# Optimization experiments

Measured on AMD Instinct MI355X. Metric: run time of the kernel, lower is better.

Reference implementation:

```python
import math
import jax, jax.numpy as jnp
from jax import lax

D_MODEL = 1024
BATCH = 8
SEQ = 2048
DEPTH = 1
DEC_BATCH = 32
DEC_SEQ = 8
PAST_LEN = 8192

HEAD_DIM = 64
N_ATT_HEADS = 8
ATT_BRANCHES = ((128, 1), (512, 4), (2048, 16))
MAX_WINDOW = 2048
ROPE_THETA = 500000.0
ROPE_DIM = HEAD_DIM // 4
N_RET_HEADS = 4
RET_QK_DIM = 64
RET_V_DIM = 128
RET_THETA = 10000.0
RET_CHUNK = 128
ATT_WIDTH = N_ATT_HEADS * HEAD_DIM
RET_QK_WIDTH = N_RET_HEADS * RET_QK_DIM
RET_V_WIDTH = N_RET_HEADS * RET_V_DIM
MIX_WIDTH = ATT_WIDTH + RET_V_WIDTH
IN_WIDTH = 3 * ATT_WIDTH + 2 * RET_QK_WIDTH + 2 * RET_V_WIDTH
D_FF = 4 * D_MODEL
EPS = 1e-6


F32 = jnp.float32


def _rms(x):
    x32 = x.astype(F32)
    return (x32 * lax.rsqrt(jnp.mean(x32 * x32, axis=-1, keepdims=True) + EPS)).astype(x.dtype)


def _adaln(c, w, b, n):
    mod = jnp.dot(jax.nn.silu(c), w) + b
    return jnp.split(mod[:, None, :], n, axis=-1)


def _partial_rope(x, pos):
    half = ROPE_DIM // 2
    inv = ROPE_THETA ** (-jnp.arange(0, ROPE_DIM, 2, dtype=F32) / ROPE_DIM)
    ang = pos.astype(F32)[:, None] * inv[None, :]
    cos = jnp.cos(ang)[None, :, None, :]
    sin = jnp.sin(ang)[None, :, None, :]
    x32 = x.astype(F32)
    x1 = x32[..., :half]
    x2 = x32[..., half:ROPE_DIM]
    out = jnp.concatenate([x1 * cos - x2 * sin, x2 * cos + x1 * sin, x32[..., ROPE_DIM:]], axis=-1)
    return out.astype(x.dtype)


def _ret_rotate(x, pos):
    inv = RET_THETA ** (-jnp.linspace(0.0, 1.0, RET_QK_DIM // 2, dtype=F32))
    ang = pos.astype(F32)[:, None] * inv[None, :]
    cos = jnp.cos(ang)[None, :, None, :]
    sin = jnp.sin(ang)[None, :, None, :]
    xr = x.astype(F32).reshape(x.shape[:-1] + (RET_QK_DIM // 2, 2))
    x1, x2 = xr[..., 0], xr[..., 1]
    return jnp.stack([x1 * cos - x2 * sin, x2 * cos + x1 * sin], axis=-1).reshape(x.shape)


def _project(z, w_in, pos):
    B, T, _ = z.shape
    p = jnp.dot(z, w_in)
    o1 = ATT_WIDTH
    o2 = o1 + ATT_WIDTH
    o3 = o2 + ATT_WIDTH
    o4 = o3 + RET_QK_WIDTH
    o5 = o4 + RET_QK_WIDTH
    o6 = o5 + RET_V_WIDTH
    qa, ka, va, qr, kr, vr, gr = jnp.split(p, [o1, o2, o3, o4, o5, o6], axis=-1)
    qa = _partial_rope(qa.reshape(B, T, N_ATT_HEADS, HEAD_DIM), pos)
    ka = _partial_rope(ka.reshape(B, T, N_ATT_HEADS, HEAD_DIM), pos)
    va = va.reshape(B, T, N_ATT_HEADS, HEAD_DIM)
    qr = _ret_rotate(qr.reshape(B, T, N_RET_HEADS, RET_QK_DIM), pos)
    kr = _ret_rotate(kr.reshape(B, T, N_RET_HEADS, RET_QK_DIM), pos) * (RET_QK_DIM ** -0.5)
    vr = vr.reshape(B, T, N_RET_HEADS, RET_V_DIM).astype(F32)
    return qa, ka, va, qr, kr, vr, gr


def _masked_softmax(s, valid):
    s = jnp.where(valid, s, -jnp.inf)
    m = jnp.max(s, axis=-1, keepdims=True)
    p = jnp.exp(s - m)
    l = jnp.sum(p, axis=-1, keepdims=True)
    return p / l, (m + jnp.log(l))[..., 0]


def _dilated_branch_prompt(q, k, v, window, dil):
    B, S, H, Dh = q.shape
    n = window // dil
    M = S // dil
    nb = -(-M // n)
    pad = nb * n - M

    def blocks(t):
        t = t.reshape(B, M, dil, H, Dh).transpose(0, 2, 1, 3, 4)
        t = jnp.pad(t, ((0, 0), (0, 0), (0, pad), (0, 0), (0, 0)))
        return t.reshape(B, dil, nb, n, H, Dh)

    def with_prev(t):
        prev = jnp.pad(t, ((0, 0), (0, 0), (1, 0), (0, 0), (0, 0), (0, 0)))[:, :, :nb]
        return jnp.concatenate([prev, t], axis=3)

    qb = blocks(q)
    kw = with_prev(blocks(k))
    vw = with_prev(blocks(v))
    s = jnp.einsum('brcqhd,brckhd->brchqk', qb, kw).astype(F32) * (HEAD_DIM ** -0.5)
    qi = jnp.arange(n)[:, None]
    kj = jnp.arange(2 * n)[None, :]
    dist = qi + n - kj
    kg = jnp.arange(nb)[:, None, None] * n - n + kj[None]
    valid = (dist[None] >= 0) & (dist[None] <= n) & (kg >= 0)
    p, lse = _masked_softmax(s, valid[None, None, :, None])
    o = jnp.einsum('brchqk,brckhd->brcqhd', p, vw.astype(F32))
    o = o.reshape(B, dil, nb * n, H, Dh)[:, :, :M].transpose(0, 2, 1, 3, 4).reshape(B, S, H, Dh)
    lse = lse.transpose(0, 1, 2, 4, 3).reshape(B, dil, nb * n, H)[:, :, :M]
    lse = lse.transpose(0, 2, 1, 3).reshape(B, S, H)
    return o, lse


def _dilated_branch_sample(q, k_all, v_all, L, window, dil):
    T = q.shape[1]
    n = window // dil
    idx = L + jnp.arange(T)[:, None] - dil * jnp.arange(n + 1)[None, :]
    valid = idx >= 0
    idxc = jnp.maximum(idx, 0)
    kg = k_all[:, idxc]
    vg = v_all[:, idxc]
    s = jnp.einsum('bqhd,bqkhd->bhqk', q, kg).astype(F32) * (HEAD_DIM ** -0.5)
    p, lse = _masked_softmax(s, valid[None, None])
    o = jnp.einsum('bhqk,bqkhd->bqhd', p, vg.astype(F32))
    return o, lse.transpose(0, 2, 1)


def _combine(outs, lses):
    w = jax.nn.softmax(jnp.stack(lses, axis=0), axis=0)
    return jnp.sum(w[..., None] * jnp.stack(outs, axis=0), axis=0)


def _retention(q, k, v, state0):
    B, T, H, dk = q.shape
    dv = v.shape[-1]
    chunk = math.gcd(T, RET_CHUNK)
    nc = T // chunk
    log_g = jnp.log1p(-jnp.exp2(-5.0 - jnp.arange(H, dtype=F32)))
    i = jnp.arange(chunk, dtype=F32)
    rel = i[:, None] - i[None, :]
    dmask = jnp.where(rel[None] >= 0, jnp.exp(jnp.maximum(rel, 0.0)[None] * log_g[:, None, None]), 0.0)
    qc = q.reshape(B, nc, chunk, H, dk)
    kc = k.reshape(B, nc, chunk, H, dk)
    vc = v.reshape(B, nc, chunk, H, dv)
    s = jnp.einsum('bnqhd,bnkhd->bnhqk', qc, kc) * dmask
    inner = jnp.einsum('bnhqk,bnkhe->bnqhe', s, vc)
    d_in = jnp.exp((chunk - 1.0 - i)[:, None] * log_g[None, :])
    d_out = jnp.exp((i + 1.0)[:, None] * log_g[None, :])
    kv = jnp.einsum('bnkhd,bnkhe->nbhde', kc * d_in[:, :, None], vc)
    g_chunk = jnp.exp(chunk * log_g)[None, :, None, None]

    def step(st, kv_c):
        return g_chunk * st + kv_c, st

    s_final, s_prev = lax.scan(step, state0, kv)
    cross = jnp.einsum('bnqhd,nbhde->bnqhe', qc * d_out[:, :, None], s_prev)
    return (inner + cross).reshape(B, T, H, dv), s_final


def _ret_out(o, g, gain):
    B, T = o.shape[:2]
    mu = jnp.mean(o, axis=-1, keepdims=True)
    var = jnp.mean(jnp.square(o - mu), axis=-1, keepdims=True)
    on = ((o - mu) * lax.rsqrt(var + EPS)).reshape(B, T, RET_V_WIDTH) * gain
    return jax.nn.silu(g.astype(F32)) * on


def _mlp(z, w1, w2):
    return jnp.dot(jnp.square(jax.nn.relu(jnp.dot(z, w1))), w2)


def _prompt_layer(x, c, w_ada, b_ada, w_in, ret_gain, w_out, w_ff1, w_ff2):
    B, S, _ = x.shape
    pos = jnp.arange(S, dtype=jnp.int32)
    sh_a, sc_a, g_a, sh_f, sc_f, g_f = _adaln(c, w_ada, b_ada, 6)
    z = _rms(x) * (1 + sc_a) + sh_a
    qa, ka, va, qr, kr, vr, gr = _project(z, w_in, pos)
    outs, lses = [], []
    for window, dil in ATT_BRANCHES:
        o, lse = _dilated_branch_prompt(qa, ka, va, window, dil)
        outs.append(o)
        lses.append(lse)
    att = _combine(outs, lses).reshape(B, S, ATT_WIDTH)
    state0 = jnp.zeros((B, N_RET_HEADS, RET_QK_DIM, RET_V_DIM), F32)
    ret, state = _retention(qr, kr, vr, state0)
    mix = jnp.concatenate([att, _ret_out(ret, gr, ret_gain)], axis=-1).astype(x.dtype)
    x = x + g_a * jnp.dot(mix, w_out)
    x = x + g_f * _mlp(_rms(x) * (1 + sc_f) + sh_f, w_ff1, w_ff2)
    keep = min(MAX_WINDOW, S)
    return x, ka[:, S - keep:], va[:, S - keep:], state


def _sample_layer(x, c, ck, cv, st, w_ada, b_ada, w_in, ret_gain, w_out, w_ff1, w_ff2):
    DB, T, _ = x.shape
    L = ck.shape[1]
    pos = PAST_LEN + jnp.arange(T, dtype=jnp.int32)
    sh_a, sc_a, g_a, sh_f, sc_f, g_f = _adaln(c, w_ada, b_ada, 6)
    z = _rms(x) * (1 + sc_a) + sh_a
    qa, ka, va, qr, kr, vr, gr = _project(z, w_in, pos)
    k_all = jnp.concatenate([ck.astype(ka.dtype), ka], axis=1)
    v_all = jnp.concatenate([cv.astype(va.dtype), va], axis=1)
    outs, lses = [], []
    for window, dil in ATT_BRANCHES:
        o, lse = _dilated_branch_sample(qa, k_all, v_all, L, window, dil)
        outs.append(o)
        lses.append(lse)
    att = _combine(outs, lses).reshape(DB, T, ATT_WIDTH)
    ret, state = _retention(qr, kr, vr, st.astype(F32))
    mix = jnp.concatenate([att, _ret_out(ret, gr, ret_gain)], axis=-1).astype(x.dtype)
    x = x + g_a * jnp.dot(mix, w_out)
    x = x + g_f * _mlp(_rms(x) * (1 + sc_f) + sh_f, w_ff1, w_ff2)
    return x, ka, va, state


def _final_norm(x, c, w, b):
    sh, sc = _adaln(c, w, b, 2)
    return _rms(x) * (1 + sc) + sh


def setup_inputs(seed: int = 0) -> dict:
    key = jax.random.key(seed)
    ks = jax.random.split(key, 16)
    cache_len = min(MAX_WINDOW, PAST_LEN)

    def nrm(k, shape, s):
        return jax.random.normal(k, shape, F32) * s

    return {
        'x_prompt': nrm(ks[0], (BATCH, SEQ, D_MODEL), 1.0),
        'x_sample': nrm(ks[1], (DEC_BATCH, DEC_SEQ, D_MODEL), 1.0),
        'c_prompt': nrm(ks[2], (BATCH, D_MODEL), 1.0),
        'c_sample': nrm(ks[3], (DEC_BATCH, D_MODEL), 1.0),
        'cache_k': nrm(ks[4], (DEPTH, DEC_BATCH, cache_len, N_ATT_HEADS, HEAD_DIM), 1.0),
        'cache_v': nrm(ks[5], (DEPTH, DEC_BATCH, cache_len, N_ATT_HEADS, HEAD_DIM), 1.0),
        'state_ret': nrm(ks[6], (DEPTH, DEC_BATCH, N_RET_HEADS, RET_QK_DIM, RET_V_DIM), 1.0),
        'w_ada': nrm(ks[7], (DEPTH, D_MODEL, 6 * D_MODEL), 0.5 * D_MODEL ** -0.5),
        'b_ada': nrm(ks[8], (DEPTH, 6 * D_MODEL), 0.02),
        'w_in': nrm(ks[9], (DEPTH, D_MODEL, IN_WIDTH), D_MODEL ** -0.5),
        'ret_gain': 1.0 + nrm(ks[10], (DEPTH, RET_V_WIDTH), 0.02),
        'w_out': nrm(ks[11], (DEPTH, MIX_WIDTH, D_MODEL), MIX_WIDTH ** -0.5),
        'w_ff1': nrm(ks[12], (DEPTH, D_MODEL, D_FF), D_MODEL ** -0.5),
        'w_ff2': nrm(ks[13], (DEPTH, D_FF, D_MODEL), D_FF ** -0.5),
        'w_ada_f': nrm(ks[14], (D_MODEL, 2 * D_MODEL), 0.5 * D_MODEL ** -0.5),
        'b_ada_f': nrm(ks[15], (2 * D_MODEL,), 0.02),
    }


def reference(x_prompt, x_sample, c_prompt, c_sample, cache_k, cache_v, state_ret,
              w_ada, b_ada, w_in, ret_gain, w_out, w_ff1, w_ff2, w_ada_f, b_ada_f):
    xp, xs = x_prompt, x_sample
    kp_l, vp_l, sp_l, ks_l, vs_l, ss_l = [], [], [], [], [], []
    for l in range(DEPTH):
        xp, kp, vp, sp = _prompt_layer(xp, c_prompt, w_ada[l], b_ada[l], w_in[l], ret_gain[l],
                                       w_out[l], w_ff1[l], w_ff2[l])
        xs, ksn, vsn, ssn = _sample_layer(xs, c_sample, cache_k[l], cache_v[l], state_ret[l],
                                          w_ada[l], b_ada[l], w_in[l], ret_gain[l],
                                          w_out[l], w_ff1[l], w_ff2[l])
        kp_l.append(kp)
        vp_l.append(vp)
        sp_l.append(sp)
        ks_l.append(ksn)
        vs_l.append(vsn)
# ... rest of the reference not shown
```

## Files before the change

kernel.hip:

```cpp
#include <hip/hip_runtime.h>
#include <hip/hip_cooperative_groups.h>
#include <cstdio>
#include <cstdint>
namespace cg = cooperative_groups;

#ifndef MK_USE_CG
#define MK_USE_CG 0
#endif
#ifndef MK_MULTI
#define MK_MULTI 0
#endif

#define LAS __attribute__((address_space(3)))
#define GAS __attribute__((address_space(1)))
typedef unsigned short bf16_t;
typedef short bf16x8 __attribute__((ext_vector_type(8)));
typedef short s16x4 __attribute__((ext_vector_type(4)));
typedef float f32x2 __attribute__((ext_vector_type(2)));
typedef float f32x4 __attribute__((ext_vector_type(4)));
typedef float f32x16 __attribute__((ext_vector_type(16)));
typedef unsigned u32x2 __attribute__((ext_vector_type(2)));
typedef unsigned u32x4 __attribute__((ext_vector_type(4)));
typedef __bf16 bf16x2_t __attribute__((ext_vector_type(2)));

// ... 117 lines not shown
    if constexpr (SP2) {
        PG8_STAGE(PG8_SB(0, 0), cB, voffB); PG8_STAGE(PG8_SB(0, 1), cB + hstep, voffB); PG8_STAGE(PG8_SA(0, 0), cA, voffA); PG8_STAGE(PG8_SA(0, 1), cA + hstep, voffA);
        if (wr == 1) PG8_BAR;
        PG8_WAIT_V(2); PG8_BAR;
        PG8_STAGE(PG8_SB(1, 0), cB + kstep, voffB); PG8_STAGE(PG8_SA(1, 0), cA + kstep, voffA); PG8_STAGE(PG8_SB(1, 1), cB + hstep + kstep, voffB);
        PG8_WAIT_V(6); PG8_BAR;
    } else {
        PG8_STAGE(PG8_SB(0, 0), cB, voffB); PG8_STAGE(PG8_SA(0, 0), cA, voffA); PG8_STAGE(PG8_SB(0, 1), cB + hstep, voffB); PG8_STAGE(PG8_SA(0, 1), cA + hstep, voffA);
        if (wr == 1) PG8_BAR;
        PG8_WAIT_V(4); PG8_BAR;
        PG8_STAGE(PG8_SB(1, 0), cB + kstep, voffB); PG8_STAGE(PG8_SA(1, 0), cA + kstep, voffA); PG8_STAGE(PG8_SB(1, 1), cB + hstep + kstep, voffB);
        PG8_WAIT_V(6); PG8_BAR;
    }
    for (;;) {
        const bool has_next = S.next(ui + 1, nxt);
        const char* nA = has_next ? (const char*)g.A + (size_t)nxt.pm * tstep : cA; const char* nB = has_next ? (const char*)g.Bt + (size_t)nxt.pn * tstep : cB;
        for (int t = 0; t < nt; t += 2) {
            const bool last = (t == nt - 2);
            const char* a1 = cA + (size_t)(t + 1) * kstep;
            const char* a2 = last ? nA : cA + (size_t)(t + 2) * kstep; const char* b2 = last ? nB : cB + (size_t)(t + 2) * kstep;
            const char* a3 = a2 + kstep; const char* b3 = b2 + kstep;
            if (last && has_next) S.a_ready(nxt);
            if constexpr (SP2) {
            PG8_LDB(B0, 0, 0); PG8_LDB(B1, 0, 1); PG8_SCHED; PG8_LDA(At, 0, 0); PG8_STAGE(PG8_SA(1, 1), a1 + hstep, voffA);
            PG8_WAIT_V(8); PG8_WAIT_L(0); PG8_BAR; PG8_MMA(0, 0, At, B0); PG8_MMA(0, 1, At, B1); PG8_BAR; PG8_SCHED;
            PG8_LDA(At, 0, 1); PG8_STAGE(PG8_SB(0, 0), b2, voffB); PG8_STAGE(PG8_SB(0, 1), b2 + hstep, voffB); PG8_STAGE(PG8_SA(0, 0), a2, voffA);
            PG8_WAIT_V(8); PG8_WAIT_L(0); PG8_BAR; PG8_MMA(1, 0, At, B0); PG8_MMA(1, 1, At, B1); PG8_BAR; PG8_SCHED;
            PG8_LDB(B0, 1, 0); PG8_LDB(B1, 1, 1); PG8_SCHED; PG8_LDA(At, 1, 0); PG8_STAGE(PG8_SA(0, 1), a2 + hstep, voffA);
            PG8_WAIT_V(8); PG8_WAIT_L(0); PG8_BAR; PG8_MMA(0, 0, At, B0); PG8_MMA(0, 1, At, B1); PG8_BAR; PG8_SCHED;
            PG8_LDA(At, 1, 1); PG8_STAGE(PG8_SB(1, 0), b3, voffB); PG8_STAGE(PG8_SB(1, 1), b3 + hstep, voffB); PG8_STAGE(PG8_SA(1, 0), a3, voffA);
            PG8_WAIT_V(8); PG8_WAIT_L(0); PG8_BAR; PG8_MMA(1, 0, At, B0); PG8_MMA(1, 1, At, B1); PG8_BAR; PG8_SCHED;
            } else {
            PG8_LDB(B0, 0, 0); PG8_SCHED; PG8_LDA(At, 0, 0); PG8_STAGE(PG8_SA(1, 1), a1 + hstep, voffA);
            PG8_WAIT_L(8); PG8_BAR; PG8_WAIT_L(0); PG8_MMA(0, 0, At, B0); PG8_BAR; PG8_SCHED;
            PG8_LDB(B1, 0, 1); PG8_STAGE(PG8_SB(0, 0), b2, voffB);
            PG8_BAR; PG8_WAIT_L(0); PG8_MMA(0, 1, At, B1); PG8_BAR;
            PG8_LDA(At, 0, 1); PG8_STAGE(PG8_SA(0, 0), a2, voffA);
            PG8_BAR; PG8_WAIT_L(0); PG8_MMA(1, 0, At, B0); PG8_BAR; PG8_SCHED;
            PG8_STAGE(PG8_SB(0, 1), b2 + hstep, voffB);
            PG8_WAIT_V(6); PG8_BAR; PG8_MMA(1, 1, At, B1); PG8_BAR;
            PG8_LDB(B0, 1, 0); PG8_SCHED; PG8_LDA(At, 1, 0); PG8_STAGE(PG8_SA(0, 1), a2 + hstep, voffA);
            PG8_WAIT_L(8); PG8_BAR; PG8_WAIT_L(0); PG8_MMA(0, 0, At, B0); PG8_BAR; PG8_SCHED;
            PG8_LDB(B1, 1, 1); PG8_STAGE(PG8_SB(1, 0), b3, voffB);
            PG8_BAR; PG8_WAIT_L(0); PG8_MMA(0, 1, At, B1); PG8_BAR;
            PG8_LDA(At, 1, 1); PG8_STAGE(PG8_SA(1, 0), a3, voffA);
            PG8_BAR; PG8_WAIT_L(0); PG8_MMA(1, 0, At, B0); PG8_BAR; PG8_SCHED;
            PG8_STAGE(PG8_SB(1, 1), b3 + hstep, voffB);
            PG8_WAIT_V(6); PG8_BAR; PG8_MMA(1, 1, At, B1); PG8_BAR;
            }
        }
        if constexpr (ALIGN_EPI) { if (wr == 0) PG8_BAR; }
        E(acc, cur, wr, wc, fr, fq); S.done(cur);
        if (!has_next) break;
#pragma unroll
        for (int a = 0; a < 2; ++a)
#pragma unroll
            for (int b = 0; b < 2; ++b)
#pragma unroll
                for (int m = 0; m < 4; ++m)
#pragma unroll
                    for (int n = 0; n < 2; ++n) acc[a][b][m][n] = (f32x4){0.f, 0.f, 0.f, 0.f};
        cur = nxt; cA = nA; cB = nB; ++ui;
        if constexpr (ALIGN_EPI) { if (wr == 1) PG8_BAR; }
    }
    PG8_WAIT_V(0);
    if constexpr (!ALIGN_EPI) { if (wr == 0) PG8_BAR; }
    PG8_BAR;
#undef PG8_SA
#undef PG8_SB
#undef PG8_STAGE
#undef PG8_LDA
#undef PG8_LDB
#undef PG8_MMA
#undef PG8_WAIT_V
#undef PG8_WAIT_L
#undef PG8_BAR
#undef PG8_SCHED
}


struct EpiInProj {
    static constexpr bool PERM = false;
    bf16_t *QA, *KA, *VA, *QR, *KR, *VR, *GR; float* out; const f32x2* tabr; const f32x2* tabt;
    template <int TY> __device__ __forceinline__ void run(const f32x4 (&acc)[2][2][4][2], const Unit& u, int wr, int wc, int fr, int fq) const {
        const int cb = (TY <= 2 || TY >= 5) ? (u.pn & 1) * 256 : 0;
#pragma unroll
        for (int ai = 0; ai < 2; ++ai)
#pragma unroll
            for (int m = 0; m < 4; ++m) {
                const int r = u.pm * BM + ai * HALF + wr * 64 + m * 16 + fr;
                const int tp = row_tab(r);
#pragma unroll
                for (int bj = 0; bj < 2; ++bj)
#pragma unroll
                    for (int n = 0; n < 2; ++n) {
                        const int col = cb + bj * HALF + wc * 32 + n * 16 + fq * 4;
                        f32x4 v = acc[ai][bj][m][n];
                        if constexpr (TY == 0 || TY == 1) {
                            if (n == 0 && (wc & 1) == 0) {
                                const f32x2* tb = tabr + tp * 8 + (fq & 1) * 4;
#pragma unroll
                                for (int e = 0; e < 4; ++e) { const float pv = __shfl_xor(v[e], 32); const f32x2 cs = tb[e];
                                    v[e] = (fq < 2) ? (v[e] * cs.x - pv * cs.y) : (v[e] * cs.x + pv * cs.y); }
                            }
                            if constexpr (TY == 0) v = v * QSCALE;
                        }
                        if constexpr (TY == 3 || TY == 4) {
                            const f32x2* tb = tabt + tp * 32 + ((col & 63) >> 1);
                            const f32x2 c0 = tb[0], c1 = tb[1];
                            const float a0 = v[0] * c0.x - v[1] * c0.y, a1 = v[1] * c0.x + v[0] * c0.y, a2 = v[2] * c1.x - v[3] * c1.y, a3 = v[3] * c1.x + v[2] * c1.y;
                            v = (f32x4){a0, a1, a2, a3};
                            if constexpr (TY == 4) v = v * 0.125f;
                        }
                        if constexpr (TY == 6) {
#pragma unroll
                            for (int e = 0; e < 4; ++e) v[e] = v[e] / (1.0f + __builtin_amdgcn_exp2f(-1.4426950408889634f * v[e]));
                        }
                        if constexpr (TY == 1 || TY == 2) {
                            float* o = out + (TY == 1 ? (r < MP ? OFF_KP : OFF_KS) : (r < MP ? OFF_VP : OFF_VS)) + (size_t)(r < MP ? r : r - MP) * 512 + col;
                            *(f32x4*)o = v;
                        }
                        bf16_t* dst; int ld;
                        if constexpr (TY == 0) { dst = QA; ld = 512; } else if constexpr (TY == 1) { dst = KA; ld = 512; } else if constexpr (TY == 2) { dst = VA; ld = 512; }
                        else if constexpr (TY == 3) { dst = QR; ld = 256; } else if constexpr (TY == 4) { dst = KR; ld = 256; } else if constexpr (TY == 5) { dst = VR; ld = 512; } else { dst = GR; ld = 512; }
                        u32x2 w; w.x = cvtpk(v[0], v[1]); w.y = cvtpk(v[2], v[3]);
                        *(u32x2*)(dst + (size_t)r * ld + col) = w;
                    }
            }
    }
    __device__ __forceinline__ void operator()(const f32x4 (&acc)[2][2][4][2], const Unit& u, int wr, int wc, int fr, int fq) const {
        const int pn = u.pn;
        if (pn < 2) run<0>(acc, u, wr, wc, fr, fq);
        else if (pn < 4) run<1>(acc, u, wr, wc, fr, fq);
        else if (pn < 6) run<2>(acc, u, wr, wc, fr, fq);
        else if (pn == 6) run<3>(acc, u, wr, wc, fr, fq);
        else if (pn == 7) run<4>(acc, u, wr, wc, fr, fq);
        else if (pn < 10) run<5>(acc, u, wr, wc, fr, fq);
        else run<6>(acc, u, wr, wc, fr, fq);
    }
};
template <bool FROM_X> struct EpiResid {
    static constexpr bool PERM = false;
    const float* xp; const float* xs; float* dst; const float* gate; int gld;
    __device__ __forceinline__ void operator()(const f32x4 (&acc)[2][2][4][2], const Unit& u, int wr, int wc, int fr, int fq) const {
#pragma unroll
        for (int ai = 0; ai < 2; ++ai)
#pragma unroll
            for (int m = 0; m < 4; ++m) {
                const int r = u.pm * BM + ai * HALF + wr * 64 + m * 16 + fr;
                const float* g = gate + (size_t)row_bidx(r) * gld;
                const float* base = FROM_X ? (r < MP ? xp + (size_t)r * D : xs + (size_t)(r - MP) * D) : dst + (size_t)r * D;
#pragma unroll
                for (int bj = 0; bj < 2; ++bj)
#pragma unroll
                    for (int n = 0; n < 2; ++n) {
                        const int col = u.pn * BM + bj * HALF + wc * 32 + n * 16 + fq * 4;
                        const f32x4 b = *(const f32x4*)(base + col), gg = *(const f32x4*)(g + col);
                        *(f32x4*)(dst + (size_t)r * D + col) = b + gg * acc[ai][bj][m][n];
                    }
            }
    }
};
struct EpiRelu2 {
    static constexpr bool PERM = true;
    bf16_t* O; int ldc;
    __device__ __forceinline__ void operator()(const f32x4 (&acc)[2][2][4][2], const Unit& u, int wr, int wc, int fr, int fq) const {
        const int row0 = u.pm * BM + wr * 64 + fr, col0 = u.pn * BM + wc * 32 + 8 * fq;
#pragma unroll
        for (int ai = 0; ai < 2; ++ai)
#pragma unroll
            for (int m = 0; m < 4; ++m) { bf16_t* rowp = O + (size_t)(row0 + ai * HALF + m * 16) * ldc + col0;
#pragma unroll
                for (int bj = 0; bj < 2; ++bj) { f32x4 v0 = acc[ai][bj][m][0], v1 = acc[ai][bj][m][1];
#pragma unroll
                    for (int e = 0; e < 4; ++e) { const float a = fmaxf(v0[e], 0.f), b = fmaxf(v1[e], 0.f); v0[e] = a * a; v1[e] = b * b; }
                    u32x4 w; w.x = cvtpk(v0[0], v0[1]); w.y = cvtpk(v0[2], v0[3]); w.z = cvtpk(v1[0], v1[1]); w.w = cvtpk(v1[2], v1[3]);
                    *(u32x4*)(rowp + bj * HALF) = w; } }
    }
};
}

struct Args { const float* in[16]; float* out; unsigned char* ws; int ph_lo, ph_hi; };
struct Frame {
    LAS unsigned char* lds;
    int tid, lane, wave, vcu, G;
    const Args* a;
#define FIN(i) ((const float*)F.a->in[i])
#define FWS(T, off) ((T*)(F.a->ws + (off)))
};
#define F_xp FIN(0)
#define F_xs FIN(1)
#define F_cp FIN(2)
#define F_cs FIN(3)
#define F_ck FIN(4)
#define F_cv FIN(5)
#define F_st FIN(6)
#define F_w_ada FIN(7)
#define F_b_ada FIN(8)
#define F_w_in FIN(9)
#define F_gain FIN(10)
#define F_w_out FIN(11)
#define F_w_ff1 FIN(12)
#define F_w_ff2 FIN(13)
#define F_w_adaf FIN(14)
#define F_b_adaf FIN(15)
#define F_out (F.a->out)
#define F_MOD FWS(float, WS_MOD)
#define F_MODF FWS(float, WS_MODF)
#define F_TABR FWS(f32x2, WS_TABR)
#define F_TABT FWS(f32x2, WS_TABT)
#define F_WIN FWS(bf16_t, WS_WIN)
#define F_WOUT FWS(bf16_t, WS_WOUT)
#define F_W1 FWS(bf16_t, WS_W1)
#define F_W2 FWS(bf16_t, WS_W2)
#define F_XN FWS(bf16_t, WS_XN)
#define F_QA FWS(bf16_t, WS_QA)
#define F_KA FWS(bf16_t, WS_KA)
#define F_VA FWS(bf16_t, WS_VA)
#define F_QR FWS(bf16_t, WS_QR)
#define F_KR FWS(bf16_t, WS_KR)
#define F_VR FWS(bf16_t, WS_VR)
#define F_GR FWS(bf16_t, WS_GR)
#define F_MIX FWS(bf16_t, WS_MIX)
#define F_H FWS(bf16_t, WS_H)
#define F_KV FWS(float, WS_KV)
#define F_X1 FWS(float, WS_X1)

__device__ __forceinline__ unsigned f2bf(float f) { unsigned u = __builtin_bit_cast(unsigned, f); return (u + 0x7fffu + ((u >> 16) & 1u)) >> 16; }
__device__ __forceinline__ unsigned pk2(float lo, float hi) { return f2bf(lo) | (f2bf(hi) << 16); }
__device__ __forceinline__ void p0_transpose_item(const float* W, int K, int N, bf16_t* WT, LAS float* scr, int item, int lane) {
    const int nblk = N / 32, kb = item / nblk, nb = item % nblk, k0 = 64 * kb, n0 = 32 * nb;
#pragma unroll 8
    for (int i = 0; i < 32; ++i) { const int kk = 2 * i + (lane >> 5); scr[kk * 33 + (lane & 31)] = W[(size_t)(k0 + kk) * N + n0 + (lane & 31)]; }
    asm volatile("s_waitcnt lgkmcnt(0)" ::: "memory");
    const int c = lane & 7;
#pragma unroll
    for (int j = 0; j < 4; ++j) { const int n = (lane >> 3) + 8 * j; const LAS float* s = scr + (8 * c) * 33 + n;
        u32x4 o; o.x = pk2(s[0 * 33], s[1 * 33]); o.y = pk2(s[2 * 33], s[3 * 33]); o.z = pk2(s[4 * 33], s[5 * 33]); o.w = pk2(s[6 * 33], s[7 * 33]);
        *(u32x4*)(WT + (size_t)(n0 + n) * K + k0 + 8 * c) = o; }
    asm volatile("s_waitcnt lgkmcnt(0)" ::: "memory");
}
__device__ __forceinline__ void sincos_d(double x, float& sn, float& cs) {
    const double k = __builtin_rint(x * 0.63661977236758134308);
    double r = __builtin_fma(-k, 1.57079632679489655800e+00, x); r = __builtin_fma(-k, 6.12323399573676603587e-17, r);
    const double r2 = r * r;
    double s = -7.6471637318198164759e-13; s = s * r2 + 1.6059043836821614599e-10; s = s * r2 - 2.5052108385441718775e-08; s = s * r2 + 2.7557319223985890653e-06;
    s = s * r2 - 1.9841269841269841270e-04; s = s * r2 + 8.3333333333333333333e-03; s = s * r2 - 1.6666666666666666667e-01; s = r + r * r2 * s;
    double c = 4.7794773323873852974e-14; c = c * r2 - 1.1470745597729724714e-11; c = c * r2 + 2.0876756987868098979e-09; c = c * r2 - 2.7557319223985890653e-07;
    c = c * r2 + 2.4801587301587301587e-05; c = c * r2 - 1.3888888888888888889e-03; c = c * r2 + 4.1666666666666666667e-02; c = c * r2 - 0.5; c = 1.0 + r2 * c;
    const int q = ((int)k) & 3;
    const double ss = (q == 0) ? s : (q == 1) ? c : (q == 2) ? -s : -c;
    const double cc = (q == 0) ? c : (q == 1) ? -s : (q == 2) ? -c : s;
    sn = (float)ss; cs = (float)cc;
}
__device__ __forceinline__ void p0_prologue(Frame& F) {
    {
        const int w = F.wave, lane = F.lane, hh = lane >> 5, cl = lane & 31;
        LAS float* sst = (LAS float*)(F.lds + w * 16384);
        for (int item = F.vcu; item < 256; item += F.G) {
            const bool fin = item >= 192; const int col = (fin ? item - 192 : item) * 32 + cl;
            const float* W = fin ? F_w_adaf : F_w_ada; const int ldw = fin ? 2048 : 6144;
            float acc[NMODB];
// ... 408 lines not shown
__device__ __forceinline__ unsigned xb_add(unsigned* p, unsigned v) { return __hip_atomic_fetch_add(p, v, __ATOMIC_RELAXED, __HIP_MEMORY_SCOPE_AGENT); }
__device__ __forceinline__ unsigned xb_xcc_id() { return (unsigned)__builtin_amdgcn_s_getreg((3 << 11) | 20) & 0xFu; }
#define XB_SPIN(cond, bar) do { unsigned _sp = 0; while (cond) { __builtin_amdgcn_s_sleep(1); \
    if ((++_sp & 255u) == 0u) { if (xb_ld(&(bar)[XB_TMO])) break; if (_sp > XB_SPIN_CAP) { atomicAdd(&(bar)[XB_TMO], 1u); break; } } } } while (0)
struct XcdBarrier { unsigned* bar; unsigned x; volatile LAS unsigned* st; };
__device__ __forceinline__ XcdBarrier xcd_barrier_post(unsigned* bar, volatile LAS unsigned* st) {
    XcdBarrier b; b.bar = bar; b.x = xb_xcc_id(); b.st = st;
    if (threadIdx.x == 0) (void)xb_add(&bar[XB_XCNT(b.x)], 1u);
    return b;
}
__device__ __forceinline__ void xcd_barrier_complete(unsigned* bar, unsigned x, unsigned& nloc, unsigned& nx) {
    const unsigned G = gridDim.x * gridDim.y * gridDim.z;
    unsigned sum, cnt, mine, sp = 0u;
    for (;;) {
        sum = 0u; cnt = 0u; mine = 0u;
#pragma unroll
        for (unsigned j = 0; j < 16; ++j) { const unsigned c = xb_ld(&bar[XB_XCNT(j)]); sum += c; cnt += (c > 0u) ? 1u : 0u; mine = (j == x) ? c : mine; }
        if (sum == G) break;
        __builtin_amdgcn_s_sleep(1);
        if ((++sp & 255u) == 0u) { if (xb_ld(&bar[XB_TMO])) break; if (sp > XB_SPIN_CAP) { atomicAdd(&bar[XB_TMO], 1u); break; } }
    }
    nloc = mine > 0u ? mine : 1u; nx = cnt > 0u ? cnt : 1u;
}
__device__ __forceinline__ void xcd_barrier(const XcdBarrier& b) {
    asm volatile("s_waitcnt vmcnt(0)" ::: "memory");
    __syncthreads();
    if (threadIdx.x == 0) {
        unsigned* bar = b.bar;
        __builtin_amdgcn_s_waitcnt(0);
        unsigned nloc = b.st[0], nx = b.st[1];
        if (nloc == 0u) { xcd_barrier_complete(bar, b.x, nloc, nx); b.st[0] = nloc; b.st[1] = nx; }
        const unsigned old = xb_add(&bar[XB_XSUB(b.x)], 1u);
        const unsigned gen = old / nloc;
        if (old + 1u == (gen + 1u) * nloc) {
            __builtin_amdgcn_fence(__ATOMIC_RELEASE, "agent");
            asm volatile("s_waitcnt vmcnt(0)" ::: "memory");
            const unsigned og = xb_add(&bar[XB_TOP], 1u);
            const unsigned tg = og / nx;
            if (og + 1u == (tg + 1u) * nx) xb_add(&bar[XB_TOPGEN], 1u);
            else XB_SPIN(xb_ld(&bar[XB_TOPGEN]) == tg, bar);
            __builtin_amdgcn_fence(__ATOMIC_ACQUIRE, "agent");
            xb_add(&bar[XB_XGEN(b.x)], 1u);
            asm volatile("s_waitcnt vmcnt(0)" ::: "memory");
        } else {
            XB_SPIN(xb_ld(&bar[XB_XGEN(b.x)]) == gen, bar);
            __builtin_amdgcn_fence(__ATOMIC_ACQUIRE, "agent");
            asm volatile("s_waitcnt vmcnt(0)" ::: "memory");
        }
    }
    __syncthreads();
}
constexpr int MISC_OFF = 131072 + 320;

constexpr int N_PHASES = 10;
__global__ void __launch_bounds__(NTHREADS, 2) fwd_kernel(Args args) {
    extern __shared__ __attribute__((aligned(16))) unsigned char lds_raw[];
    Frame F;
    F.lds = (LAS unsigned char*)lds_raw;
    F.tid = threadIdx.x; F.lane = F.tid & 63; F.wave = __builtin_amdgcn_readfirstlane(F.tid >> 6);
    F.G = gridDim.x; { const int bx = blockIdx.x; F.vcu = (F.G % 8 == 0) ? (bx % 8) * (F.G / 8) + bx / 8 : bx; }
    F.a = &args;
    const int lo = args.ph_lo, hi = args.ph_hi;
#ifndef PH_MASK
#define PH_MASK 0x3ff
#endif
#define IN(k) ((((PH_MASK) >> (k)) & 1) && lo <= (k) && (k) < hi)
#if MK_MULTI
#define SEAM(k) do { } while (0)
#elif MK_USE_CG
    cg::grid_group grid = cg::this_grid();
#define SEAM(k) do { if (IN(k) && IN((k) + 1)) grid.sync(); } while (0)
#else
    volatile LAS unsigned* MISC = (volatile LAS unsigned*)(F.lds + MISC_OFF);
    if (F.tid < 32) MISC[F.tid] = 0u;
    __syncthreads();
    XcdBarrier bar = xcd_barrier_post((unsigned*)(args.ws + WS_CTL), MISC + 8);
#define SEAM(k) do { if (IN(k) && IN((k) + 1)) xcd_barrier(bar); } while (0)
#endif
    if (IN(0)) p0_prologue(F);
    SEAM(0);
    if (IN(1)) norm_rows<0>(F);
    SEAM(1);
    if (IN(2)) {
        pg8::Gemm g{F_XN, F_WIN, M, NIN, D}; pg8::StaticOrder S; S.init(M, NIN, F.G, (int)blockIdx.x);
        pg8::EpiInProj E{F_QA, F_KA, F_VA, F_QR, F_KR, F_VR, F_GR, F_out, F_TABR, F_TABT};
        pg8::gemm_phase<pg8::EpiInProj, pg8::StaticOrder, true, true>(F.lds, g, S, E);
    }
    SEAM(2);
    if (IN(3)) {
        for (int it = 0; it < 2; ++it) {
            const int bh = F.vcu >> 2, qq = F.vcu & 3, rh = qq & 1, c = (qq >> 1) == 0 ? (it == 0 ? 0 : 3) : (it == 0 ? 1 : 2);
            if (F.vcu < 256) prompt_attn_tile(F, bh >> 3, bh & 7, 8 * rh + F.wave, c, F.lds + F.wave * 4096);
        }
        __syncthreads();
        for (int it = F.vcu; it < 512; it += F.G) ret_kv_item(F, it >> 6, (it >> 4) & 3, it & 15);
    }
    SEAM(3);
    if (IN(4)) {
        for (int it = F.vcu; it < 256; it += F.G) { const int bh = it >> 3, qq = it & 7;
            ret_out_item(F, bh >> 2, bh & 3, qq); ret_out_item(F, bh >> 2, bh & 3, 15 - qq); }
        for (int it = F.vcu; it < 256; it += F.G) sample_attn_item(F, it >> 3, it & 7);
        for (int it = F.vcu; it < 128; it += F.G) ret_sample_item(F, it >> 2, it & 3);
    }
    SEAM(4);
    if (IN(5)) {
        pg8::Gemm g{F_MIX, F_WOUT, M, D, D}; pg8::StaticOrder S; S.init(M, D, F.G, (int)blockIdx.x);
        pg8::EpiResid<true> E{F_xp, F_xs, F_X1, F_MOD + 2048, 6144};
        pg8::gemm_phase<pg8::EpiResid<true>, pg8::StaticOrder, true, true>(F.lds, g, S, E);
    }
    SEAM(5);
    if (IN(6)) norm_rows<1>(F);
    SEAM(6);
    if (IN(7)) {
        pg8::Gemm g{F_XN, F_W1, M, FF, D}; pg8::StaticOrder S; S.init(M, FF, F.G, (int)blockIdx.x);
        pg8::EpiRelu2 E{F_H, FF};
        pg8::gemm_phase<pg8::EpiRelu2, pg8::StaticOrder, true, true>(F.lds, g, S, E);
    }
    SEAM(7);
    if (IN(8)) {
        pg8::Gemm g{F_H, F_W2, M, D, FF}; pg8::StaticOrder S; S.init(M, D, F.G, (int)blockIdx.x);
        pg8::EpiResid<false> E{nullptr, nullptr, F_X1, F_MOD + 5120, 6144};
        pg8::gemm_phase<pg8::EpiResid<false>, pg8::StaticOrder, true, true>(F.lds, g, S, E);
    }
    SEAM(8);
    if (IN(9)) norm_rows<2>(F);
#undef IN
#undef SEAM
}

extern "C" void kernel_launch(void* const* d_in, const int* in_sizes, int n_in, void* d_out, int out_size, void* d_ws, size_t ws_size, hipStream_t stream) {
    static int grid = 0;
    if (grid == 0) {
        if (n_in != 16 || out_size != OUT_TOTAL || ws_size < WS_END) { fprintf(stderr, "kernel_launch: unexpected problem shape (n_in %d out %d ws %zu)\n", n_in, out_size, ws_size); grid = -1; return; }
        int dev = 0, cus = 0, per_cu = 0;
        if (hipGetDevice(&dev) != hipSuccess || hipDeviceGetAttribute(&cus, hipDeviceAttributeMultiprocessorCount, dev) != hipSuccess) { grid = -1; return; }
        if (hipFuncSetAttribute((const void*)fwd_kernel, hipFuncAttributeMaxDynamicSharedMemorySize, LDS_BYTES) != hipSuccess) { fprintf(stderr, "kernel_launch: hipFuncSetAttribute failed\n"); grid = -1; return; }
        if (hipOccupancyMaxActiveBlocksPerMultiprocessor(&per_cu, (const void*)fwd_kernel, NTHREADS, LDS_BYTES) != hipSuccess || per_cu < 1) { fprintf(stderr, "kernel_launch: occupancy query says %d\n", per_cu); per_cu = 1; }
        (void)hipGetLastError();
        grid = cus;
        if (grid > cus * per_cu) grid = cus * per_cu;
        if (grid != 256) fprintf(stderr, "kernel_launch: note: grid %d\n", grid);
    }
    if (grid < 0) return;
    if (hipMemsetAsync((char*)d_ws + WS_CTL, 0, 16384, stream) != hipSuccess) { fprintf(stderr, "kernel_launch: memset of the barrier words failed\n"); return; }
    Args a{};
    for (int i = 0; i < 16; ++i) a.in[i] = (const float*)d_in[i];
    a.out = (float*)d_out; a.ws = (unsigned char*)d_ws;
#if MK_MULTI
    for (int p = 0; p < N_PHASES; ++p) { a.ph_lo = p; a.ph_hi = p + 1; hipLaunchKernelGGL(fwd_kernel, dim3(grid), dim3(NTHREADS), LDS_BYTES, stream, a); }
#else
    a.ph_lo = 0; a.ph_hi = N_PHASES;
    void* kargs[] = {&a};
    hipError_t e = hipLaunchCooperativeKernel((const void*)fwd_kernel, dim3(grid), dim3(NTHREADS), kargs, LDS_BYTES, stream);
    if (e != hipSuccess) fprintf(stderr, "kernel_launch: cooperative launch failed: %s (grid %d)\n", hipGetErrorString(e), grid);
#endif
}
```

Before: 893.0 us.

## Split sample rows out of the big GEMMs into a split-K skinny GEMM path

Each of the four GEMM phases now runs the tiled GEMM only over the prompt rows (MP = 16384). The 256 sample-decode rows go to a new split-K skinny GEMM in which 8 waves each take a slice of K and reduce their partial sums through LDS. The epilogues were refactored into per-element functions so both paths share them. The aim is to avoid padding the 256-row decode batch into full 256-row tiles of the large GEMM and to spread that small work across CUs. The cost is extra LDS reductions and syncs, plus skinny units that may be unevenly distributed across CUs.

```diff
diff --git a/kernel.hip b/kernel.hip
--- a/kernel.hip
+++ b/kernel.hip
@@ -223,6 +223,38 @@
 struct EpiInProj {
     static constexpr bool PERM = false;
     bf16_t *QA, *KA, *VA, *QR, *KR, *VR, *GR; float* out; const f32x2* tabr; const f32x2* tabt;
+    template <int TY> __device__ __forceinline__ void elem_t(int r, int col, f32x4 v, bool rope16, int fq) const {
+        const int tp = row_tab(r);
+        if constexpr (TY == 0 || TY == 1) {
+            if (rope16) {
+                const f32x2* tb = tabr + tp * 8 + (fq & 1) * 4;
+#pragma unroll
+                for (int e = 0; e < 4; ++e) { const float pv = __shfl_xor(v[e], 32); const f32x2 cs = tb[e];
+                    v[e] = (fq < 2) ? (v[e] * cs.x - pv * cs.y) : (v[e] * cs.x + pv * cs.y); }
+            }
+            if constexpr (TY == 0) v = v * QSCALE;
+        }
+        if constexpr (TY == 3 || TY == 4) {
+            const f32x2* tb = tabt + tp * 32 + ((col & 63) >> 1);
+            const f32x2 c0 = tb[0], c1 = tb[1];
+            const float a0 = v[0] * c0.x - v[1] * c0.y, a1 = v[1] * c0.x + v[0] * c0.y, a2 = v[2] * c1.x - v[3] * c1.y, a3 = v[3] * c1.x + v[2] * c1.y;
+            v = (f32x4){a0, a1, a2, a3};
+            if constexpr (TY == 4) v = v * 0.125f;
+        }
+        if constexpr (TY == 6) {
+#pragma unroll
+            for (int e = 0; e < 4; ++e) v[e] = v[e] / (1.0f + __builtin_amdgcn_exp2f(-1.4426950408889634f * v[e]));
+        }
+        if constexpr (TY == 1 || TY == 2) {
+            float* o = out + (TY == 1 ? (r < MP ? OFF_KP : OFF_KS) : (r < MP ? OFF_VP : OFF_VS)) + (size_t)(r < MP ? r : r - MP) * 512 + col;
+            *(f32x4*)o = v;
+        }
+        bf16_t* dst; int ld;
+        if constexpr (TY == 0) { dst = QA; ld = 512; } else if constexpr (TY == 1) { dst = KA; ld = 512; } else if constexpr (TY == 2) { dst = VA; ld = 512; }
+        else if constexpr (TY == 3) { dst = QR; ld = 256; } else if constexpr (TY == 4) { dst = KR; ld = 256; } else if constexpr (TY == 5) { dst = VR; ld = 512; } else { dst = GR; ld = 512; }
+        u32x2 w; w.x = cvtpk(v[0], v[1]); w.y = cvtpk(v[2], v[3]);
+        *(u32x2*)(dst + (size_t)r * ld + col) = w;
+    }
     template <int TY> __device__ __forceinline__ void run(const f32x4 (&acc)[2][2][4][2], const Unit& u, int wr, int wc, int fr, int fq) const {
         const int cb = (TY <= 2 || TY >= 5) ? (u.pn & 1) * 256 : 0;
 #pragma unroll
@@ -230,43 +262,10 @@
 #pragma unroll
             for (int m = 0; m < 4; ++m) {
                 const int r = u.pm * BM + ai * HALF + wr * 64 + m * 16 + fr;
-                const int tp = row_tab(r);
 #pragma unroll
                 for (int bj = 0; bj < 2; ++bj)
 #pragma unroll
-                    for (int n = 0; n < 2; ++n) {
-                        const int col = cb + bj * HALF + wc * 32 + n * 16 + fq * 4;
-                        f32x4 v = acc[ai][bj][m][n];
-                        if constexpr (TY == 0 || TY == 1) {
-                            if (n == 0 && (wc & 1) == 0) {
-                                const f32x2* tb = tabr + tp * 8 + (fq & 1) * 4;
-#pragma unroll
-                                for (int e = 0; e < 4; ++e) { const float pv = __shfl_xor(v[e], 32); const f32x2 cs = tb[e];
-                                    v[e] = (fq < 2) ? (v[e] * cs.x - pv * cs.y) : (v[e] * cs.x + pv * cs.y); }
-                            }
-                            if constexpr (TY == 0) v = v * QSCALE;
-                        }
-                        if constexpr (TY == 3 || TY == 4) {
-                            const f32x2* tb = tabt + tp * 32 + ((col & 63) >> 1);
-                            const f32x2 c0 = tb[0], c1 = tb[1];
-                            const float a0 = v[0] * c0.x - v[1] * c0.y, a1 = v[1] * c0.x + v[0] * c0.y, a2 = v[2] * c1.x - v[3] * c1.y, a3 = v[3] * c1.x + v[2] * c1.y;
-                            v = (f32x4){a0, a1, a2, a3};
-                            if constexpr (TY == 4) v = v * 0.125f;
-                        }
-                        if constexpr (TY == 6) {
-#pragma unroll
-                            for (int e = 0; e < 4; ++e) v[e] = v[e] / (1.0f + __builtin_amdgcn_exp2f(-1.4426950408889634f * v[e]));
-                        }
-                        if constexpr (TY == 1 || TY == 2) {
-                            float* o = out + (TY == 1 ? (r < MP ? OFF_KP : OFF_KS) : (r < MP ? OFF_VP : OFF_VS)) + (size_t)(r < MP ? r : r - MP) * 512 + col;
-                            *(f32x4*)o = v;
-                        }
-                        bf16_t* dst; int ld;
-                        if constexpr (TY == 0) { dst = QA; ld = 512; } else if constexpr (TY == 1) { dst = KA; ld = 512; } else if constexpr (TY == 2) { dst = VA; ld = 512; }
-                        else if constexpr (TY == 3) { dst = QR; ld = 256; } else if constexpr (TY == 4) { dst = KR; ld = 256; } else if constexpr (TY == 5) { dst = VR; ld = 512; } else { dst = GR; ld = 512; }
-                        u32x2 w; w.x = cvtpk(v[0], v[1]); w.y = cvtpk(v[2], v[3]);
-                        *(u32x2*)(dst + (size_t)r * ld + col) = w;
-                    }
+                    for (int n = 0; n < 2; ++n) elem_t<TY>(r, cb + bj * HALF + wc * 32 + n * 16 + fq * 4, acc[ai][bj][m][n], n == 0 && (wc & 1) == 0, fq);
             }
     }
     __device__ __forceinline__ void operator()(const f32x4 (&acc)[2][2][4][2], const Unit& u, int wr, int wc, int fr, int fq) const {
@@ -279,32 +278,48 @@
         else if (pn < 10) run<5>(acc, u, wr, wc, fr, fq);
         else run<6>(acc, u, wr, wc, fr, fq);
     }
+    __device__ __forceinline__ void elem(int r, int gc, f32x4 v, int fq) const {
+        const int pn = __builtin_amdgcn_readfirstlane(gc >> 8); const bool rope16 = __builtin_amdgcn_readfirstlane(gc & 48) == 0;
+        if (pn < 2) elem_t<0>(r, gc, v, rope16, fq);
+        else if (pn < 4) elem_t<1>(r, gc - 512, v, rope16, fq);
+        else if (pn < 6) elem_t<2>(r, gc - 1024, v, false, fq);
+        else if (pn == 6) elem_t<3>(r, gc - 1536, v, false, fq);
+        else if (pn == 7) elem_t<4>(r, gc - 1792, v, false, fq);
+        else if (pn < 10) elem_t<5>(r, gc - 2048, v, false, fq);
+        else elem_t<6>(r, gc - 2560, v, false, fq);
+    }
 };
 template <bool FROM_X> struct EpiResid {
     static constexpr bool PERM = false;
     const float* xp; const float* xs; float* dst; const float* gate; int gld;
+    __device__ __forceinline__ void elem(int r, int col, f32x4 v, int) const {
+        const float* g = gate + (size_t)row_bidx(r) * gld;
+        const float* base = FROM_X ? (r < MP ? xp + (size_t)r * D : xs + (size_t)(r - MP) * D) : dst + (size_t)r * D;
+        const f32x4 b = *(const f32x4*)(base + col), gg = *(const f32x4*)(g + col);
+        *(f32x4*)(dst + (size_t)r * D + col) = b + gg * v;
+    }
     __device__ __forceinline__ void operator()(const f32x4 (&acc)[2][2][4][2], const Unit& u, int wr, int wc, int fr, int fq) const {
 #pragma unroll
         for (int ai = 0; ai < 2; ++ai)
 #pragma unroll
             for (int m = 0; m < 4; ++m) {
                 const int r = u.pm * BM + ai * HALF + wr * 64 + m * 16 + fr;
-                const float* g = gate + (size_t)row_bidx(r) * gld;
-                const float* base = FROM_X ? (r < MP ? xp + (size_t)r * D : xs + (size_t)(r - MP) * D) : dst + (size_t)r * D;
 #pragma unroll
                 for (int bj = 0; bj < 2; ++bj)
 #pragma unroll
-                    for (int n = 0; n < 2; ++n) {
-                        const int col = u.pn * BM + bj * HALF + wc * 32 + n * 16 + fq * 4;
-                        const f32x4 b = *(const f32x4*)(base + col), gg = *(const f32x4*)(g + col);
-                        *(f32x4*)(dst + (size_t)r * D + col) = b + gg * acc[ai][bj][m][n];
-                    }
+                    for (int n = 0; n < 2; ++n) elem(r, u.pn * BM + bj * HALF + wc * 32 + n * 16 + fq * 4, acc[ai][bj][m][n], fq);
             }
     }
 };
 struct EpiRelu2 {
     static constexpr bool PERM = true;
     bf16_t* O; int ldc;
+    __device__ __forceinline__ void elem(int r, int col, f32x4 v, int) const {
+#pragma unroll
+        for (int e = 0; e < 4; ++e) { const float a = fmaxf(v[e], 0.f); v[e] = a * a; }
+        u32x2 w; w.x = cvtpk(v[0], v[1]); w.y = cvtpk(v[2], v[3]);
+        *(u32x2*)(O + (size_t)r * ldc + col) = w;
+    }
     __device__ __forceinline__ void operator()(const f32x4 (&acc)[2][2][4][2], const Unit& u, int wr, int wc, int fr, int fq) const {
         const int row0 = u.pm * BM + wr * 64 + fr, col0 = u.pn * BM + wc * 32 + 8 * fq;
 #pragma unroll
@@ -319,6 +334,49 @@
                     *(u32x4*)(rowp + bj * HALF) = w; } }
     }
 };
+
+template <int NT, class Epi>
+__device__ __forceinline__ void skinny_unit(PG8_LAS unsigned char* lds, const bf16_t* A, const bf16_t* Bt, int K, int mblk, int nblk, const Epi& E) {
+    const int tid = threadIdx.x, w = __builtin_amdgcn_readfirstlane(tid >> 6), lane = tid & 63, fr = lane & 15, fq = lane >> 4;
+    const int kw = K >> 3;
+    f32x4 acc[4][NT];
+#pragma unroll
+    for (int mt = 0; mt < 4; ++mt)
+#pragma unroll
+        for (int nt = 0; nt < NT; ++nt) acc[mt][nt] = (f32x4){0.f, 0.f, 0.f, 0.f};
+    const bf16_t* ap = A + (size_t)(mblk * 64 + fr) * K + w * kw + 8 * fq;
+    const bf16_t* bp = Bt + (size_t)(nblk * 16 * NT + fr) * K + w * kw + 8 * fq;
+#pragma unroll 2
+    for (int ks = 0; ks < kw; ks += 32) {
+        bf16x8 af[4], bfr[NT];
+#pragma unroll
+        for (int mt = 0; mt < 4; ++mt) af[mt] = *(const bf16x8*)(ap + (size_t)mt * 16 * K + ks);
+#pragma unroll
+        for (int nt = 0; nt < NT; ++nt) bfr[nt] = *(const bf16x8*)(bp + (size_t)nt * 16 * K + ks);
+#pragma unroll
+        for (int mt = 0; mt < 4; ++mt)
+#pragma unroll
+            for (int nt = 0; nt < NT; ++nt) acc[mt][nt] = __builtin_amdgcn_mfma_f32_16x16x32_bf16(bfr[nt], af[mt], acc[mt][nt], 0, 0, 0);
+    }
+    PG8_LAS f32x4* red = (PG8_LAS f32x4*)lds;
+#pragma unroll
+    for (int mt = 0; mt < 4; ++mt)
+#pragma unroll
+        for (int nt = 0; nt < NT; ++nt) red[((w * 4 + mt) * NT + nt) * 64 + lane] = acc[mt][nt];
+    __syncthreads();
+    for (int t = w; t < 4 * NT; t += 8) { const int mt = t / NT, nt = t % NT;
+        f32x4 v = red[(mt * NT + nt) * 64 + lane];
+#pragma unroll
+        for (int ww = 1; ww < 8; ++ww) v = v + red[((ww * 4 + mt) * NT + nt) * 64 + lane];
+        E.elem(MP + mblk * 64 + mt * 16 + fr, (nblk * NT + nt) * 16 + 4 * fq, v, fq);
+    }
+    __syncthreads();
+}
+template <int NT, class Epi>
+__device__ __forceinline__ void skinny_gemm(PG8_LAS unsigned char* lds, const bf16_t* Asample, const bf16_t* Bt, int N, int K, int first, int G, const Epi& E) {
+    const int ncol = N / (16 * NT), nunits = 4 * ncol;
+    for (int u = first; u < nunits; u += G) skinny_unit<NT, Epi>(lds, Asample, Bt, K, u / ncol, u % ncol, E);
+}
 }
 
 struct Args { const float* in[16]; float* out; unsigned char* ws; int ph_lo, ph_hi; };
@@ -893,9 +951,10 @@
     if (IN(1)) norm_rows<0>(F);
     SEAM(1);
     if (IN(2)) {
-        pg8::Gemm g{F_XN, F_WIN, M, NIN, D}; pg8::StaticOrder S; S.init(M, NIN, F.G, (int)blockIdx.x);
+        pg8::Gemm g{F_XN, F_WIN, MP, NIN, D}; pg8::StaticOrder S; S.init(MP, NIN, F.G, (int)blockIdx.x);
         pg8::EpiInProj E{F_QA, F_KA, F_VA, F_QR, F_KR, F_VR, F_GR, F_out, F_TABR, F_TABT};
         pg8::gemm_phase<pg8::EpiInProj, pg8::StaticOrder, true, true>(F.lds, g, S, E);
+        pg8::skinny_gemm<4, pg8::EpiInProj>(F.lds, F_XN + (size_t)MP * D, F_WIN, NIN, D, F.vcu, F.G, E);
     }
     SEAM(2);
     if (IN(3)) {
@@ -915,23 +974,26 @@
     }
     SEAM(4);
     if (IN(5)) {
-        pg8::Gemm g{F_MIX, F_WOUT, M, D, D}; pg8::StaticOrder S; S.init(M, D, F.G, (int)blockIdx.x);
+        pg8::Gemm g{F_MIX, F_WOUT, MP, D, D}; pg8::StaticOrder S; S.init(MP, D, F.G, (int)blockIdx.x);
         pg8::EpiResid<true> E{F_xp, F_xs, F_X1, F_MOD + 2048, 6144};
         pg8::gemm_phase<pg8::EpiResid<true>, pg8::StaticOrder, true, true>(F.lds, g, S, E);
+        pg8::skinny_gemm<1, pg8::EpiResid<true>>(F.lds, F_MIX + (size_t)MP * D, F_WOUT, D, D, F.vcu, F.G, E);
     }
     SEAM(5);
     if (IN(6)) norm_rows<1>(F);
     SEAM(6);
     if (IN(7)) {
-        pg8::Gemm g{F_XN, F_W1, M, FF, D}; pg8::StaticOrder S; S.init(M, FF, F.G, (int)blockIdx.x);
+        pg8::Gemm g{F_XN, F_W1, MP, FF, D}; pg8::StaticOrder S; S.init(MP, FF, F.G, (int)blockIdx.x);
         pg8::EpiRelu2 E{F_H, FF};
         pg8::gemm_phase<pg8::EpiRelu2, pg8::StaticOrder, true, true>(F.lds, g, S, E);
+        pg8::skinny_gemm<4, pg8::EpiRelu2>(F.lds, F_XN + (size_t)MP * D, F_W1, FF, D, F.vcu, F.G, E);
     }
     SEAM(7);
     if (IN(8)) {
-        pg8::Gemm g{F_H, F_W2, M, D, FF}; pg8::StaticOrder S; S.init(M, D, F.G, (int)blockIdx.x);
+        pg8::Gemm g{F_H, F_W2, MP, D, FF}; pg8::StaticOrder S; S.init(MP, D, F.G, (int)blockIdx.x);
         pg8::EpiResid<false> E{nullptr, nullptr, F_X1, F_MOD + 5120, 6144};
         pg8::gemm_phase<pg8::EpiResid<false>, pg8::StaticOrder, true, true>(F.lds, g, S, E);
+        pg8::skinny_gemm<1, pg8::EpiResid<false>>(F.lds, F_H + (size_t)MP * FF, F_W2, D, FF, F.vcu, F.G, E);
     }
     SEAM(8);
     if (IN(9)) norm_rows<2>(F);
```

Measured after the change: 811.1 us. -9.2%, faster.
